# Performance work log

Hardware: AMD Instinct MI355X
Metric: run time of the kernel (lower is better)

## Reference

```python
"""Two layers of a chunk-causal hybrid streaming-encoder trunk.

Each layer: h = RMSNorm_pre(x); one combined input projection of h feeds three parallel
token mixers (A: chunked gMLP spatial gating, B: multi-head latent attention with a
decoupled rotary key, C: RG-LRU recurrence after a width-4 causal depthwise conv), each
multiplied by its own SiLU gate path, projected to D_MODEL, merged by per-channel sigmoid
gates (also columns of the combined projection), passed through one output projection,
RMSNorm_post, and added to the residual.

Input  x: (BATCH, SEQ, D_MODEL) float32.  Output: (BATCH, SEQ, D_MODEL).
All per-layer parameters are stacked along a leading DEPTH axis.
"""
import math
import jax, jax.numpy as jnp
from jax import lax
import numpy as np


D_MODEL = 1024
BATCH = 8
SEQ = 2048
DEPTH = 2

CHUNK = 64
EPS = 1e-6

GM_WIDTH = 1024
GM_GROUPS = 4
GM_BLOCK = 128

MLA_HEADS = 8
MLA_NOPE = 128
MLA_ROPE = 64
MLA_VDIM = 128
MLA_QK_DIM = MLA_NOPE + MLA_ROPE
MLA_Q_RANK = 384
MLA_KV_RANK = 256
MLA_WIDTH = MLA_HEADS * MLA_VDIM
ROPE_THETA = 10000.0
Q_BLOCK = 128

LRU_WIDTH = 1280
LRU_BLOCKS = 16
LRU_BW = LRU_WIDTH // LRU_BLOCKS
LRU_C = 8.0
CONV_W = 4

IN_SIZES = (GM_WIDTH, GM_WIDTH, GM_WIDTH, MLA_Q_RANK, MLA_KV_RANK, MLA_ROPE, MLA_WIDTH,
            LRU_WIDTH, LRU_WIDTH, D_MODEL, D_MODEL, D_MODEL)
N_IN = sum(IN_SIZES)


def _split_points():
    return [int(s) for s in np.cumsum(IN_SIZES)[:-1]]


def rmsnorm(x, g):
    xf = x.astype(jnp.float32)
    y = xf * lax.rsqrt(jnp.mean(xf * xf, axis=-1, keepdims=True) + EPS)
    return (y * g.astype(jnp.float32)).astype(x.dtype)


def layernorm(x, g, b):
    xf = x.astype(jnp.float32)
    mu = jnp.mean(xf, axis=-1, keepdims=True)
    var = jnp.mean(jnp.square(xf - mu), axis=-1, keepdims=True)
    y = (xf - mu) * lax.rsqrt(var + EPS)
    return (y * g.astype(jnp.float32) + b.astype(jnp.float32)).astype(x.dtype)


def rope(t, cos, sin):
    half = t.shape[-1] // 2
    t1, t2 = t[..., :half], t[..., half:]
    return jnp.concatenate([t1 * cos - t2 * sin, t2 * cos + t1 * sin], axis=-1)


def gmlp_spatial(u, v, ln_g, ln_b, ws, bs):
    B, S, _ = v.shape
    v = layernorm(v, ln_g, ln_b)
    vb = v.reshape(B, S // GM_BLOCK, GM_BLOCK, GM_GROUPS, GM_WIDTH // GM_GROUPS)
    idx = jnp.arange(GM_BLOCK)
    mask = (idx[None, :] // CHUNK) <= (idx[:, None] // CHUNK)
    ws_m = jnp.where(mask[None], ws, jnp.zeros_like(ws))
    sv = jnp.einsum('gij,bnjgc->bnigc', ws_m, vb) + bs.T[None, None, :, :, None]
    return u * sv.reshape(B, S, GM_WIDTH)


def mla_attention(c_q, c_kv, k_rope_in, q_norm_g, w_uq, kv_norm_g, w_ukv):
    B, S, _ = c_q.shape
    H = MLA_HEADS
    q = (rmsnorm(c_q, q_norm_g) @ w_uq).reshape(B, S, H, MLA_QK_DIM)
    kv = (rmsnorm(c_kv, kv_norm_g) @ w_ukv).reshape(B, S, H, MLA_NOPE + MLA_VDIM)
    q_nope, q_rope = q[..., :MLA_NOPE], q[..., MLA_NOPE:]
    k_nope, v = kv[..., :MLA_NOPE], kv[..., MLA_NOPE:]

    pos = jnp.arange(S, dtype=jnp.float32)
    inv_freq = ROPE_THETA ** (-jnp.arange(0, MLA_ROPE, 2, dtype=jnp.float32) / MLA_ROPE)
    ang = pos[:, None] * inv_freq[None, :]
    cos = jnp.cos(ang).astype(q.dtype)
    sin = jnp.sin(ang).astype(q.dtype)
    q_rope = rope(q_rope, cos[None, :, None, :], sin[None, :, None, :])
    k_rope = rope(k_rope_in, cos[None], sin[None])

    q = jnp.concatenate([q_nope, q_rope], axis=-1)
    k = jnp.concatenate([k_nope, jnp.broadcast_to(k_rope[:, :, None, :], (B, S, H, MLA_ROPE))], axis=-1)
    scale = 1.0 / math.sqrt(MLA_QK_DIM)
    nb = S // Q_BLOCK
    qb = q.reshape(B, nb, Q_BLOCK, H, MLA_QK_DIM).transpose(1, 0, 2, 3, 4)
    key_chunk = jnp.arange(S) // CHUNK

    def one_block(args):
        qi, bi = args
        s = jnp.einsum('bqhd,bkhd->bhqk', qi, k).astype(jnp.float32) * scale
        q_chunk = (bi * Q_BLOCK + jnp.arange(Q_BLOCK)) // CHUNK
        mask = key_chunk[None, :] <= q_chunk[:, None]
        s = jnp.where(mask[None, None], s, -1e30)
        p = jax.nn.softmax(s, axis=-1).astype(v.dtype)
        return jnp.einsum('bhqk,bkhd->bqhd', p, v)

    o = lax.map(one_block, (qb, jnp.arange(nb)))
    return o.transpose(1, 0, 2, 3, 4).reshape(B, S, MLA_WIDTH)


def rg_lru(x_c, conv_w, conv_b, w_a, b_a, w_x, b_x, lam):
    B, S, C = x_c.shape
    xc = lax.conv_general_dilated(
        x_c, conv_w[:, None, :].astype(x_c.dtype), window_strides=(1,), padding=[(CONV_W - 1, 0)],
        dimension_numbers=('NWC', 'WIO', 'NWC'), feature_group_count=C) + conv_b
    xb = xc.reshape(B, S, LRU_BLOCKS, LRU_BW)
    r = jax.nn.sigmoid(jnp.einsum('bshi,hij->bshj', xb, w_a).reshape(B, S, C) + b_a)
    i = jax.nn.sigmoid(jnp.einsum('bshi,hij->bshj', xb, w_x).reshape(B, S, C) + b_x)
    rf = r.astype(jnp.float32)
    log_a = -LRU_C * rf * jax.nn.softplus(-lam.astype(jnp.float32))
    a = jnp.exp(log_a)
    mult = jnp.sqrt(jnp.maximum(1.0 - jnp.exp(2.0 * log_a), 0.0))
    bterm = mult * (i.astype(jnp.float32) * xc.astype(jnp.float32))

    def combine(e1, e2):
        a1, b1 = e1
        a2, b2 = e2
        return a1 * a2, a2 * b1 + b2

    _, h = lax.associative_scan(combine, (a, bterm), axis=1)
    return h.astype(x_c.dtype)


def setup_inputs(seed: int = 0) -> dict:
    key = jax.random.key(seed)
    ks = iter(jax.random.split(key, 32))
    L, D = DEPTH, D_MODEL

    def nrm(shape, scale):
        return jax.random.normal(next(ks), shape, jnp.float32) * scale

    def gain(shape):
        return 1.0 + nrm(shape, 0.02)

    a_init = jax.random.uniform(next(ks), (L, LRU_WIDTH), jnp.float32, 0.9, 0.999)
    s = a_init ** (1.0 / LRU_C)
    lam = jnp.log(s) - jnp.log1p(-s)

    return {
        "x": nrm((BATCH, SEQ, D), 1.0),
        "pre_norm_g": gain((L, D)),
        "w_in": nrm((L, D, N_IN), D ** -0.5),
        "gm_ln_g": gain((L, GM_WIDTH)),
        "gm_ln_b": nrm((L, GM_WIDTH), 0.02),
        "gm_ws": nrm((L, GM_GROUPS, GM_BLOCK, GM_BLOCK), GM_BLOCK ** -0.5),
        "gm_bs": 1.0 + nrm((L, GM_GROUPS, GM_BLOCK), 0.02),
        "mla_q_norm_g": gain((L, MLA_Q_RANK)),
        "mla_w_uq": nrm((L, MLA_Q_RANK, MLA_HEADS * MLA_QK_DIM), MLA_Q_RANK ** -0.5),
        "mla_kv_norm_g": gain((L, MLA_KV_RANK)),
        "mla_w_ukv": nrm((L, MLA_KV_RANK, MLA_HEADS * (MLA_NOPE + MLA_VDIM)), MLA_KV_RANK ** -0.5),
        "lru_conv_w": nrm((L, CONV_W, LRU_WIDTH), CONV_W ** -0.5),
        "lru_conv_b": nrm((L, LRU_WIDTH), 0.01),
        "lru_w_a": nrm((L, LRU_BLOCKS, LRU_BW, LRU_BW), LRU_BW ** -0.5),
        "lru_b_a": nrm((L, LRU_WIDTH), 0.01),
        "lru_w_x": nrm((L, LRU_BLOCKS, LRU_BW, LRU_BW), LRU_BW ** -0.5),
        "lru_b_x": nrm((L, LRU_WIDTH), 0.01),
        "lru_lambda": lam,
        "w_proj_a": nrm((L, GM_WIDTH, D), GM_WIDTH ** -0.5),
        "w_proj_b": nrm((L, MLA_WIDTH, D), MLA_WIDTH ** -0.5),
        "w_proj_c": nrm((L, LRU_WIDTH, D), LRU_WIDTH ** -0.5),
        "w_out": nrm((L, D, D), D ** -0.5),
        "post_norm_g": gain((L, D)),
    }


def reference(x, pre_norm_g, w_in, gm_ln_g, gm_ln_b, gm_ws, gm_bs, mla_q_norm_g, mla_w_uq,
              mla_kv_norm_g, mla_w_ukv, lru_conv_w, lru_conv_b, lru_w_a, lru_b_a, lru_w_x,
              lru_b_x, lru_lambda, w_proj_a, w_proj_b, w_proj_c, w_out, post_norm_g):
    cuts = _split_points()
    for l in range(DEPTH):
        h = rmsnorm(x, pre_norm_g[l])
        proj = h @ w_in[l]
        (u, v, z_a, c_q, c_kv, k_rope, z_b, x_c, z_c,
         g_a, g_b, g_c) = jnp.split(proj, cuts, axis=-1)

        y_a = gmlp_spatial(u, v, gm_ln_g[l], gm_ln_b[l], gm_ws[l], gm_bs[l]) * jax.nn.silu(z_a)
        y_b = mla_attention(c_q, c_kv, k_rope, mla_q_norm_g[l], mla_w_uq[l],
                            mla_kv_norm_g[l], mla_w_ukv[l]) * jax.nn.silu(z_b)
        y_c = rg_lru(x_c, lru_conv_w[l], lru_conv_b[l], lru_w_a[l], lru_b_a[l],
                     lru_w_x[l], lru_b_x[l], lru_lambda[l]) * jax.nn.silu(z_c)

        merged = (jax.nn.sigmoid(g_a) * (y_a @ w_proj_a[l])
                  + jax.nn.sigmoid(g_b) * (y_b @ w_proj_b[l])
                  + jax.nn.sigmoid(g_c) * (y_c @ w_proj_c[l]))
        x = x + rmsnorm(merged @ w_out[l], post_norm_g[l])
    return x
```

## Files before the change

kernel.hip:

```cpp
#define MK_PROBE 0
#include <hip/hip_runtime.h>
#include <cstdio>
#include <cstdint>

#define LAS __attribute__((address_space(3)))
#define GAS __attribute__((address_space(1)))
typedef unsigned short bf16_t;
typedef short bf16x8 __attribute__((ext_vector_type(8)));
typedef short s16x4 __attribute__((ext_vector_type(4)));
typedef float f32x2 __attribute__((ext_vector_type(2)));
typedef float f32x4 __attribute__((ext_vector_type(4)));
typedef float f32x16 __attribute__((ext_vector_type(16)));
typedef unsigned u32x2 __attribute__((ext_vector_type(2)));
typedef unsigned u32x4 __attribute__((ext_vector_type(4)));
typedef __bf16 bf16x2_t __attribute__((ext_vector_type(2)));

__device__ __forceinline__ unsigned pk_bf16(float lo, float hi) { f32x2 v = {lo, hi}; bf16x2_t b = __builtin_convertvector(v, bf16x2_t); return __builtin_bit_cast(unsigned, b); }
__device__ __forceinline__ float bf_lo(unsigned w) { return __uint_as_float(w << 16); }
__device__ __forceinline__ float bf_hi(unsigned w) { return __uint_as_float(w & 0xffff0000u); }
__device__ __forceinline__ float bf1(bf16_t h) { return __uint_as_float(((unsigned)h) << 16); }
__device__ __forceinline__ bf16_t f2bf(float f) { return (bf16_t)(pk_bf16(f, 0.f) & 0xffffu); }
__device__ __forceinline__ float fsigmoid(float x) { return __builtin_amdgcn_rcpf(1.f + __expf(-x)); }
__device__ __forceinline__ float fsilu(float x) { return x * __builtin_amdgcn_rcpf(1.f + __expf(-x)); }
template <int XM> __device__ __forceinline__ float sx(float v) { return __int_as_float(__builtin_amdgcn_ds_swizzle(__float_as_int(v), (XM << 10) | 0x1f)); }
__device__ __forceinline__ float xsum32(float v) { auto rr = __builtin_amdgcn_permlane32_swap(__float_as_uint(v), __float_as_uint(v), false, false); return __uint_as_float(rr[0]) + __uint_as_float(rr[1]); }
__device__ __forceinline__ float wave_sum(float v) { v += sx<1>(v); v += sx<2>(v); v += sx<4>(v); v += sx<8>(v); v += sx<16>(v); return xsum32(v); }
#define LDS_WAIT() asm volatile("s_waitcnt lgkmcnt(0)" ::: "memory")
#define VM_WAIT() asm volatile("s_waitcnt vmcnt(0)" ::: "memory")

namespace g8 {
constexpr int BM = 256, BK = 64, HALF = 128, HTB = HALF * BK * 2, STAGE_BYTES = 8 * HTB, NXCD = 8, WGM = 8;
__host__ __device__ __forceinline__ int lds_byte(int r, int c) { const int st = (r >> 4) * 2 + (c >> 5), rr = r & 15, cc = c & 31, ob = rr * 64 + cc * 2; return st * 1024 + (ob ^ (((ob >> 9) & 1) << 5)); }
__host__ __device__ __forceinline__ void stage_rc(int b, int& R, int& C) { const int st = b / 1024, sb = b % 1024, swz = sb ^ (((sb >> 9) & 1) << 5); R = (st >> 1) * 16 + swz / 64; C = (st & 1) * 32 + (swz % 64) / 2; }
__host__ __device__ __forceinline__ int perm32(int rho) { const int n = rho >> 4, i = rho & 15; return 8 * (i >> 2) + 4 * n + (i & 3); }

struct UnitD { const char* A; const char* B; int nt, pm, pn, kind; };
constexpr int KEEP_ACC = 0x100;

struct TileOrder {
    int nM, nN, nwg, G, c;
    __device__ void init(int nM_, int nN_, int G_, int c_) { nM = nM_; nN = nN_; nwg = nM * nN; G = G_; c = c_; }
    __device__ bool tile(int i, int& pm, int& pn) const {
        const long L = (long)i * G + c; if (L >= nwg) return false;
        int wgid = (int)L; { const int q = nwg / NXCD, r = nwg % NXCD, xcd = wgid % NXCD, off = wgid / NXCD; wgid = (xcd < r ? xcd * (q + 1) : r * (q + 1) + (xcd - r) * q) + off; }
        const int nig = WGM * nN, gid = wgid / nig, fm = gid * WGM, gsz = (nM - fm) < WGM ? (nM - fm) : WGM;
        pm = fm + ((wgid % nig) % gsz); pn = (wgid % nig) / gsz; return true;
    }
};

template <class Sched, class Epi>
__device__ __forceinline__ void gemm_stream(LAS unsigned char* lds, int tid_in, const unsigned lda, const unsigned ldb, const Sched& S, const Epi& E) {
    int tid_ = tid_in; asm volatile("" : "+v"(tid_));
    const int tid = tid_, wid = __builtin_amdgcn_readfirstlane(tid >> 6), lane = tid & 63, wr = wid >> 2, wc = wid & 3, fr = lane & 15, fq = lane >> 4;
    unsigned voffA[2], voffB[2];
#pragma unroll
    for (int i = 0; i < 2; ++i) { int R, C; stage_rc(tid * 16 + i * 8192, R, C); const int Rb = (R & ~31) + perm32(R & 31);
        voffA[i] = (unsigned)R * lda + (unsigned)C * 2u; voffB[i] = (unsigned)Rb * ldb + (unsigned)C * 2u; }
    const size_t kstep = (size_t)(BK * 2);
    const size_t hstepA = (size_t)HALF * lda, hstepB = (size_t)HALF * ldb;
    const unsigned ldsw = (unsigned)wid * 1024u;
    const int aoff = lds_byte(wr * 64 + fr, fq * 8), boff = lds_byte(wc * 32 + fr, fq * 8);
#define G8_SA(b, h) (((b) * 2 + (h)) * HTB)
#define G8_SB(b, h) ((4 + (b) * 2 + (h)) * HTB)
#define G8_STAGE(bufoff, gbase, voff) do { _Pragma("unroll") for (int _i = 0; _i < 2; ++_i) \
        __builtin_amdgcn_global_load_lds((const unsigned*)((const char*)(gbase) + (voff)[_i]), (LAS unsigned*)(lds + (bufoff) + ldsw + _i * 8192), 16, 0, 0); } while (0)
#define G8_LDA(dst, b, h) do { _Pragma("unroll") for (int m = 0; m < 4; ++m) _Pragma("unroll") for (int k = 0; k < 2; ++k) dst[m][k] = *(const LAS bf16x8*)(lds + G8_SA(b, h) + aoff + m * 2048 + k * 1024); } while (0)
#define G8_LDB(dst, b, h) do { _Pragma("unroll") for (int n = 0; n < 2; ++n) _Pragma("unroll") for (int k = 0; k < 2; ++k) dst[n][k] = *(const LAS bf16x8*)(lds + G8_SB(b, h) + boff + n * 2048 + k * 1024); } while (0)
#define G8_MMA(ai, bj, At, Bt) do { __builtin_amdgcn_s_setprio(1); _Pragma("unroll") for (int m = 0; m < 4; ++m) _Pragma("unroll") for (int n = 0; n < 2; ++n) _Pragma("unroll") for (int k = 0; k < 2; ++k) \
        acc[ai][bj][m][n] = __builtin_amdgcn_mfma_f32_16x16x32_bf16(Bt[n][k], At[m][k], acc[ai][bj][m][n], 0, 0, 0); __builtin_amdgcn_s_setprio(0); } while (0)
#define G8_WAIT_V(n) asm volatile("s_waitcnt vmcnt(" #n ")" ::: "memory")
#define G8_WAIT_L(n) asm volatile("s_waitcnt lgkmcnt(" #n ")" ::: "memory")
#define G8_BAR __builtin_amdgcn_s_barrier()
#define G8_SCHED __builtin_amdgcn_sched_barrier(0)
    UnitD cur, nxt; int ui = 0;
    if (!S.next(0, cur)) return;
    f32x4 acc[2][2][4][2];
#pragma unroll
    for (int a = 0; a < 2; ++a)
#pragma unroll
        for (int b = 0; b < 2; ++b)
#pragma unroll
            for (int m = 0; m < 4; ++m)
#pragma unroll
                for (int n = 0; n < 2; ++n) acc[a][b][m][n] = (f32x4){0.f, 0.f, 0.f, 0.f};
    bf16x8 At[4][2], B0[2][2], B1[2][2];
    const char* cA = cur.A; const char* cB = cur.B;
    G8_STAGE(G8_SB(0, 0), cB, voffB); G8_STAGE(G8_SB(0, 1), cB + hstepB, voffB); G8_STAGE(G8_SA(0, 0), cA, voffA); G8_STAGE(G8_SA(0, 1), cA + hstepA, voffA);
    if (wr == 1) G8_BAR;
    G8_WAIT_V(2); G8_BAR;
    G8_STAGE(G8_SB(1, 0), cB + kstep, voffB); G8_STAGE(G8_SA(1, 0), cA + kstep, voffA); G8_STAGE(G8_SB(1, 1), cB + hstepB + kstep, voffB);
    G8_WAIT_V(6); G8_BAR;
    for (;;) {
        const bool has_next = S.next(ui + 1, nxt);
        const char* nA = has_next ? nxt.A : cA; const char* nB = has_next ? nxt.B : cB;
        const int nt = cur.nt;
        for (int t = 0; t < nt; t += 2) {
            const bool last = (t == nt - 2);
            const char* a1 = cA + (size_t)(t + 1) * kstep;
            const char* a2 = last ? nA : cA + (size_t)(t + 2) * kstep; const char* b2 = last ? nB : cB + (size_t)(t + 2) * kstep;
            const char* a3 = a2 + kstep; const char* b3 = b2 + kstep;
            G8_LDB(B0, 0, 0); G8_LDB(B1, 0, 1); G8_SCHED; G8_LDA(At, 0, 0); G8_STAGE(G8_SA(1, 1), a1 + hstepA, voffA);
            G8_WAIT_V(8); G8_WAIT_L(0); G8_BAR; G8_MMA(0, 0, At, B0); G8_MMA(0, 1, At, B1); G8_BAR; G8_SCHED;
            G8_LDA(At, 0, 1); G8_STAGE(G8_SB(0, 0), b2, voffB); G8_STAGE(G8_SB(0, 1), b2 + hstepB, voffB); G8_STAGE(G8_SA(0, 0), a2, voffA);
            G8_WAIT_V(8); G8_WAIT_L(0); G8_BAR; G8_MMA(1, 0, At, B0); G8_MMA(1, 1, At, B1); G8_BAR; G8_SCHED;
            G8_LDB(B0, 1, 0); G8_LDB(B1, 1, 1); G8_SCHED; G8_LDA(At, 1, 0); G8_STAGE(G8_SA(0, 1), a2 + hstepA, voffA);
            G8_WAIT_V(8); G8_WAIT_L(0); G8_BAR; G8_MMA(0, 0, At, B0); G8_MMA(0, 1, At, B1); G8_BAR; G8_SCHED;
            G8_LDA(At, 1, 1); G8_STAGE(G8_SB(1, 0), b3, voffB); G8_STAGE(G8_SB(1, 1), b3 + hstepB, voffB); G8_STAGE(G8_SA(1, 0), a3, voffA);
            G8_WAIT_V(8); G8_WAIT_L(0); G8_BAR; G8_MMA(1, 0, At, B0); G8_MMA(1, 1, At, B1); G8_BAR; G8_SCHED;
        }
        if (wr == 0) G8_BAR;
        { UnitD eu = cur; int fr_ = fr, fq_ = fq; asm volatile("" : "+s"(eu.pm), "+s"(eu.pn), "+v"(fr_), "+v"(fq_)); E(acc, eu, wr, wc, fr_, fq_); }
        if (!has_next) break;
        if (!(cur.kind & KEEP_ACC)) {
#pragma unroll
            for (int a = 0; a < 2; ++a)
#pragma unroll
                for (int b = 0; b < 2; ++b)
#pragma unroll
                    for (int m = 0; m < 4; ++m)
#pragma unroll
                        for (int n = 0; n < 2; ++n) acc[a][b][m][n] = (f32x4){0.f, 0.f, 0.f, 0.f};
        }
        cur = nxt; cA = nA; cB = nB; ++ui;
        if (wr == 1) G8_BAR;
    }
    G8_WAIT_V(0);
    G8_BAR;
#undef G8_SA
#undef G8_SB
#undef G8_STAGE
#undef G8_LDA
#undef G8_LDB
#undef G8_MMA
#undef G8_WAIT_V
#undef G8_WAIT_L
#undef G8_BAR
#undef G8_SCHED
}
}

#define XB_TMO      128
#define XB_XCNT(j)  (256  + 64 * (j))
#define XB_XSUB(j)  (1280 + 64 * (j))
#define XB_XGEN(j)  (2304 + 64 * (j))
#define XB_TOP      3328
#define XB_TOPGEN   3392
#define XCD_BAR_WORDS 3456
#define XB_SPIN_CAP (1u << 18)
__device__ __forceinline__ unsigned xb_ld(unsigned* p)              { return __hip_atomic_load(p, __ATOMIC_RELAXED, __HIP_MEMORY_SCOPE_AGENT); }
__device__ __forceinline__ unsigned xb_add(unsigned* p, unsigned v) { return __hip_atomic_fetch_add(p, v, __ATOMIC_RELAXED, __HIP_MEMORY_SCOPE_AGENT); }
__device__ __forceinline__ unsigned xb_xcc_id() { return (unsigned)__builtin_amdgcn_s_getreg((3 << 11) | 20) & 0xFu; }
#define XB_SPIN(cond, bar) do { unsigned _sp = 0; while (cond) { __builtin_amdgcn_s_sleep(1); \
    if ((++_sp & 255u) == 0u) { if (xb_ld(&(bar)[XB_TMO])) break; if (_sp > XB_SPIN_CAP) { atomicAdd(&(bar)[XB_TMO], 1u); break; } } } } while (0)
struct XcdBarrier { unsigned* bar; unsigned x; volatile LAS unsigned* st; };
__device__ __forceinline__ XcdBarrier xcd_barrier_post(unsigned* bar, volatile LAS unsigned* st) {
    XcdBarrier b; b.bar = bar; b.x = xb_xcc_id(); b.st = st;
    if (threadIdx.x == 0) (void)xb_add(&bar[XB_XCNT(b.x)], 1u);
    return b;
}
__device__ __forceinline__ void xcd_barrier_complete(unsigned* bar, unsigned x, unsigned& nloc, unsigned& nx) {
    const unsigned G = gridDim.x * gridDim.y * gridDim.z;
    unsigned sum, cnt, mine, sp = 0u;
    for (;;) {
        sum = 0u; cnt = 0u; mine = 0u;
#pragma unroll
        for (unsigned j = 0; j < 16; ++j) { const unsigned c = xb_ld(&bar[XB_XCNT(j)]); sum += c; cnt += (c > 0u) ? 1u : 0u; mine = (j == x) ? c : mine; }
        if (sum == G) break;
        __builtin_amdgcn_s_sleep(1);
        if ((++sp & 255u) == 0u) { if (xb_ld(&bar[XB_TMO])) break; if (sp > XB_SPIN_CAP) { atomicAdd(&bar[XB_TMO], 1u); break; } }
    }
    nloc = mine > 0u ? mine : 1u; nx = cnt > 0u ? cnt : 1u;
}
__device__ __forceinline__ void xcd_barrier(const XcdBarrier& b) {
    asm volatile("s_waitcnt vmcnt(0)" ::: "memory");
    __syncthreads();
    if (threadIdx.x == 0) {
        unsigned* bar = b.bar; unsigned bx = b.x; asm volatile("" : "+s"(bar), "+s"(bx));
        __builtin_amdgcn_s_waitcnt(0);
        unsigned nloc = b.st[0], nx = b.st[1];
        if (nloc == 0u) { xcd_barrier_complete(bar, bx, nloc, nx); b.st[0] = nloc; b.st[1] = nx; }
// ... 2 lines not shown
        if (old + 1u == (gen + 1u) * nloc) {
            __builtin_amdgcn_fence(__ATOMIC_RELEASE, "agent");
            asm volatile("s_waitcnt vmcnt(0)" ::: "memory");
            const unsigned og = xb_add(&bar[XB_TOP], 1u);
            const unsigned tg = og / nx;
            if (og + 1u == (tg + 1u) * nx) xb_add(&bar[XB_TOPGEN], 1u);
            else XB_SPIN(xb_ld(&bar[XB_TOPGEN]) == tg, bar);
            __builtin_amdgcn_fence(__ATOMIC_ACQUIRE, "agent");
            xb_add(&bar[XB_XGEN(bx)], 1u);
            asm volatile("s_waitcnt vmcnt(0)" ::: "memory");
        } else {
            XB_SPIN(xb_ld(&bar[XB_XGEN(bx)]) == gen, bar);
            __builtin_amdgcn_fence(__ATOMIC_ACQUIRE, "agent");
            asm volatile("s_waitcnt vmcnt(0)" ::: "memory");
        }
    }
    __syncthreads();
}
constexpr int T = 16384, DM = 1024, SEQ = 2048, NBATCH = 8, DEPTH = 2, N_IN = 10432;
constexpr int NWAVES = 8;
constexpr float EPS = 1e-6f;
constexpr size_t MiB = 1u << 20;
constexpr size_t WS_CTL = 0, CTL_ZERO_BYTES = 64 * 1024;
constexpr size_t WS_WB = 1 * MiB;
constexpr size_t WB_W1T = 0;
constexpr size_t WB_W2T = WB_W1T + (size_t)4352 * 1024 * 2;
constexpr size_t WB_WQT = WB_W2T + (size_t)6144 * 1024 * 2;
constexpr size_t WB_WKVT = WB_WQT + (size_t)1536 * 384 * 2;
constexpr size_t WB_WPT = WB_WKVT + (size_t)2048 * 384 * 2;
constexpr size_t WB_WOT = WB_WPT + (size_t)1024 * 3328 * 2;
constexpr size_t WB_END = WB_WOT + (size_t)1024 * 1024 * 2;
static_assert(WB_END <= 32 * MiB, "weights region");
constexpr size_t WS_H = 33 * MiB;
constexpr size_t WS_Y = 65 * MiB;
constexpr int YLD = 3328;
constexpr size_t WS_BIG = 169 * MiB;
constexpr size_t WS_MISC = WS_BIG;
constexpr size_t WS_XC = WS_MISC + 24 * MiB;
constexpr size_t WS_Q = WS_XC + 40 * MiB;
constexpr size_t WS_VV = WS_Q + 48 * MiB;
constexpr size_t WS_KR = WS_VV + 32 * MiB;
constexpr size_t WS_V1 = WS_BIG;
constexpr size_t WS_G = WS_V1 + 32 * MiB;
constexpr size_t WS_O = WS_BIG;
constexpr size_t WS_SMALL = 315 * MiB;
constexpr size_t WS_SLAB = WS_SMALL;
constexpr size_t WS_AGG = WS_SLAB + 1536 * 1024;
constexpr size_t WS_ROPE = WS_AGG + 2560 * 1024;
constexpr size_t WS_LW = WS_ROPE + 512 * 1024;
constexpr size_t WS_GMW = WS_LW + 480 * 1024;
constexpr size_t WS_LCT = WS_GMW + 128 * 1024;
constexpr size_t WS_END = WS_LCT + 64 * 1024;
static_assert(WS_KR + 2 * MiB <= WS_SMALL && WS_G + 96 * MiB <= WS_SMALL && WS_END <= 326 * MiB, "d_ws map");
constexpr int CW_BAR = 1024;
static_assert((CW_BAR + XCD_BAR_WORDS) * 4 <= (int)CTL_ZERO_BYTES, "ctl");
constexpr int RING_BYTES = 131072, MISC_OFF = RING_BYTES + 320, LDS_BYTES = 147456;

enum { I_X = 0, I_PRE_G, I_W_IN, I_GM_LN_G, I_GM_LN_B, I_GM_WS, I_GM_BS, I_QN_G, I_W_UQ, I_KVN_G, I_W_UKV, I_CONV_W, I_CONV_B, I_W_A, I_B_A, I_W_X, I_B_X, I_LAM,
       I_W_PA, I_W_PB, I_W_PC, I_W_OUT, I_POST_G, N_INPUTS };
struct Args { const float* in[N_INPUTS]; float* out; unsigned char* ws; int ph_lo, ph_hi, probe, pad; };

struct Frame { LAS unsigned char* lds; int wave, vcu, G; };
__device__ __forceinline__ int lane_id() { int l; asm volatile("v_mbcnt_lo_u32_b32 %0, -1, 0\n\tv_mbcnt_hi_u32_b32 %0, -1, %0" : "=v"(l)); return l; }

__device__ __forceinline__ float softplus_neg(float x) { const float e = __expf(-x);
    const float p = e * (1.f - e * (0.5f - e * (0.33333334f - e * (0.25f - e * (0.2f - e * (0.16666667f - e * (0.14285715f - e * 0.125f)))))));
    return (e < 0.2f) ? p : __logf(1.f + e); }
struct MapW1 { __device__ __forceinline__ int operator()(int j) const {
    if (j < 384) return 3072 + j; if (j < 640) return 3456 + (j - 384); if (j < 704) { const int jj = j - 640, g = jj >> 3, e = jj & 7; return 3712 + (e < 4 ? 4 * g + e : 32 + 4 * g + (e - 4)); } if (j < 768) return -1;
    if (j < 2048) return 4800 + (j - 768); if (j < 3328) return 6080 + (j - 2048); return 3776 + (j - 3328); } };
struct MapW2 { __device__ __forceinline__ int operator()(int j) const {
    if (j < 2048) { const int tl = j >> 8, lc = j & 255; return (lc < 128) ? (128 * tl + lc) : (2048 + 128 * tl + (lc - 128)); }
    if (j < 3072) return 1024 + (j - 2048); return 7360 + (j - 3072); } };
struct MapQ { __device__ __forceinline__ int operator()(int j) const {
    if (j < 1024) { const int hd = j >> 7, d = j & 127; return hd * 192 + d; }
    const int jj = j - 1024, hh = jj >> 6, w = jj & 63, g = w >> 3, e = w & 7; return hh * 192 + (e < 4 ? 128 + 4 * g + e : 160 + 4 * g + (e - 4)); } };
struct MapId { __device__ __forceinline__ int operator()(int j) const { return j; } };

template <class Map>
__device__ __forceinline__ void tr_item(const float* W, int ldw, int nkb  , bf16_t* WT, int ldt, const Map map, const float* kscale, LAS float* scr, int item, int lane) {
    const int kb = item % nkb, nb = item / nkb, k0 = 64 * kb, n0 = 32 * nb;
    const int nn = lane & 31; const int sc = map(n0 + nn);
    float wv[32];
    const float* wp = W + (size_t)(k0 + (lane >> 5)) * ldw + (sc >= 0 ? sc : 0);
#pragma unroll
    for (int i = 0; i < 32; ++i) wv[i] = (sc >= 0) ? wp[(size_t)(2 * i) * ldw] : 0.f;
#pragma unroll
    for (int i = 0; i < 32; ++i) { const int kk = 2 * i + (lane >> 5); float v = wv[i]; if (kscale) v *= kscale[k0 + kk]; scr[kk * 33 + nn] = v; }
    LDS_WAIT(); asm volatile("" ::: "memory");
    const int c = lane & 7;
#pragma unroll
    for (int j = 0; j < 4; ++j) { const int n = (lane >> 3) + 8 * j; const LAS float* s = scr + (8 * c) * 33 + n;
        u32x4 o; o.x = pk_bf16(s[0 * 33], s[1 * 33]); o.y = pk_bf16(s[2 * 33], s[3 * 33]); o.z = pk_bf16(s[4 * 33], s[5 * 33]); o.w = pk_bf16(s[6 * 33], s[7 * 33]);
        *(u32x4*)(WT + (size_t)(n0 + n) * ldt + k0 + 8 * c) = o; }
    LDS_WAIT(); asm volatile("" ::: "memory");
}

__device__ __forceinline__ void convert_weights(const Frame& F, const Args& a, unsigned char* ws, int l) {
    const int lane = lane_id();
    LAS float* scr = (LAS float*)(F.lds + F.wave * 16384);
    const int gw = F.vcu * NWAVES + F.wave, NGW = F.G * NWAVES;
    unsigned char* wb = ws + WS_WB;
    constexpr int I1 = 16 * (4352 / 32), I2 = 16 * (6144 / 32), IQ = 6 * (1536 / 32), IKV = 4 * (2048 / 32), IPA = 16 * 32, IPB = 16 * 32, IPC = 20 * 32, IO = 16 * 32;
    constexpr int NITEMS = I1 + I2 + IQ + IKV + IPA + IPB + IPC + IO;
    const float* w_in = a.in[I_W_IN] + (size_t)l * 1024 * N_IN;
    for (int it = gw; it < NITEMS; it += NGW) {
// ... 156 lines not shown
    bf16_t* y; bf16_t* v1; bf16_t* g; float* vslab;
    __device__ __forceinline__ void operator()(f32x4 (&acc)[2][2][4][2], const UnitD& u, int wr, int wc, int fr, int fq) const {
        const int pn = u.pn, rowp = wr * 64 + fr, lc = wc * 32 + 8 * fq;
#pragma unroll
        for (int ai = 0; ai < 2; ++ai)
#pragma unroll
            for (int m = 0; m < 4; ++m) { const size_t r = (size_t)u.pm * 256 + rowp + ai * 128 + m * 16;
                if (pn < 8) { const f32x4 u0 = acc[ai][0][m][0], u1 = acc[ai][0][m][1], z0 = acc[ai][1][m][0], z1 = acc[ai][1][m][1];
                    u32x4 w; w.x = pk_bf16(u0.x * fsilu(z0.x), u0.y * fsilu(z0.y)); w.y = pk_bf16(u0.z * fsilu(z0.z), u0.w * fsilu(z0.w));
                    w.z = pk_bf16(u1.x * fsilu(z1.x), u1.y * fsilu(z1.y)); w.w = pk_bf16(u1.z * fsilu(z1.z), u1.w * fsilu(z1.w));
                    *(u32x4*)(y + r * YLD + 128 * pn + lc) = w; }
                else {
#pragma unroll
                    for (int bj = 0; bj < 2; ++bj) { f32x4 v0 = acc[ai][bj][m][0], v1_ = acc[ai][bj][m][1]; bf16_t* p;
                        if (pn < 12) { p = v1 + r * 1024 + 256 * (pn - 8) + 128 * bj + lc;
                            float s1 = (v0.x + v0.y) + (v0.z + v0.w) + (v1_.x + v1_.y) + (v1_.z + v1_.w);
                            float s2 = (v0.x * v0.x + v0.y * v0.y) + (v0.z * v0.z + v0.w * v0.w) + (v1_.x * v1_.x + v1_.y * v1_.y) + (v1_.z * v1_.z + v1_.w * v1_.w);
                            s1 += sx<16>(s1); s1 = xsum32(s1); s2 += sx<16>(s2); s2 = xsum32(s2);
                            if (fq == 0) *(f32x2*)(vslab + r * 64 + (((pn - 8) * 2 + bj) * 4 + wc) * 2) = (f32x2){s1, s2}; }
                        else { p = g + r * 3072 + 256 * (pn - 12) + 128 * bj + lc;
                            v0.x = fsigmoid(v0.x); v0.y = fsigmoid(v0.y); v0.z = fsigmoid(v0.z); v0.w = fsigmoid(v0.w); v1_.x = fsigmoid(v1_.x); v1_.y = fsigmoid(v1_.y); v1_.z = fsigmoid(v1_.z); v1_.w = fsigmoid(v1_.w); }
                        u32x4 w; w.x = pk_bf16(v0.x, v0.y); w.y = pk_bf16(v0.z, v0.w); w.z = pk_bf16(v1_.x, v1_.y); w.w = pk_bf16(v1_.z, v1_.w); *(u32x4*)p = w; } } }
    }
};

struct SchedF {
    g8::TileOrder ord; const char* A; const char* B;
    __device__ __forceinline__ bool next(int i, UnitD& u) const { if (i >= 3) return false; int pm, pn; if (!ord.tile(0, pm, pn)) return false;
        const size_t ko = (i == 0) ? 0 : (i == 1 ? 1024 * 2 : 2048 * 2);
        u.A = A + (size_t)pm * 256 * (YLD * 2) + ko; u.B = B + (size_t)pn * 256 * (YLD * 2) + ko; u.nt = (i == 2) ? 20 : 16; u.pm = pm; u.pn = pn; u.kind = (i < 2) ? (i | g8::KEEP_ACC) : i; return true; }
};
struct EpiF {
    const bf16_t* g; bf16_t* merged;
    __device__ __forceinline__ void operator()(f32x4 (&acc)[2][2][4][2], const UnitD& u, int wr, int wc, int fr, int fq) const {
        const int seg = u.kind & 3, rowp = wr * 64 + fr, lc = wc * 32 + 8 * fq;
#pragma unroll
        for (int ai = 0; ai < 2; ++ai)
#pragma unroll
            for (int m = 0; m < 4; ++m) { const size_t r = (size_t)u.pm * 256 + rowp + ai * 128 + m * 16;
#pragma unroll
                for (int bj = 0; bj < 2; ++bj) { const int col = 256 * u.pn + 128 * bj + lc; const bf16_t* gp = g + r * 3072 + seg * 1024 + col;
                    const u32x4 a = *(const u32x4*)gp; f32x4 f0, f1;
                    f0.x = bf_lo(a.x); f0.y = bf_hi(a.x); f0.z = bf_lo(a.y); f0.w = bf_hi(a.y); f1.x = bf_lo(a.z); f1.y = bf_hi(a.z); f1.z = bf_lo(a.w); f1.w = bf_hi(a.w);
                    if (seg < 2) { const u32x4 b = *(const u32x4*)(gp + 1024);
                        f0.x *= __builtin_amdgcn_rcpf(bf_lo(b.x)); f0.y *= __builtin_amdgcn_rcpf(bf_hi(b.x)); f0.z *= __builtin_amdgcn_rcpf(bf_lo(b.y)); f0.w *= __builtin_amdgcn_rcpf(bf_hi(b.y));
                        f1.x *= __builtin_amdgcn_rcpf(bf_lo(b.z)); f1.y *= __builtin_amdgcn_rcpf(bf_hi(b.z)); f1.z *= __builtin_amdgcn_rcpf(bf_lo(b.w)); f1.w *= __builtin_amdgcn_rcpf(bf_hi(b.w));
                        acc[ai][bj][m][0] *= f0; acc[ai][bj][m][1] *= f1; }
                    else { const f32x4 v0 = acc[ai][bj][m][0] * f0, v1 = acc[ai][bj][m][1] * f1;
                        u32x4 w; w.x = pk_bf16(v0.x, v0.y); w.y = pk_bf16(v0.z, v0.w); w.z = pk_bf16(v1.x, v1.y); w.w = pk_bf16(v1.z, v1.w);
                        *(u32x4*)(merged + r * 1024 + col) = w; } } }
    }
};

struct SchedG {
    g8::TileOrder ord; const char* A; const char* B;
    __device__ __forceinline__ bool next(int i, UnitD& u) const { int pm, pn; if (!ord.tile(i, pm, pn)) return false;
        u.A = A + (size_t)pm * 256 * 2048; u.B = B + (size_t)pn * 256 * 2048; u.nt = 16; u.pm = pm; u.pn = pn; u.kind = 0; return true; }
};
struct EpiG {
    bf16_t* o;
    __device__ __forceinline__ void operator()(f32x4 (&acc)[2][2][4][2], const UnitD& u, int wr, int wc, int fr, int fq) const {
        const int rowp = wr * 64 + fr, lc = wc * 32 + 8 * fq;
#pragma unroll
        for (int ai = 0; ai < 2; ++ai)
#pragma unroll
            for (int m = 0; m < 4; ++m) { bf16_t* p = o + ((size_t)u.pm * 256 + rowp + ai * 128 + m * 16) * 1024 + 256 * u.pn + lc;
#pragma unroll
                for (int bj = 0; bj < 2; ++bj) { const f32x4 v0 = acc[ai][bj][m][0], v1 = acc[ai][bj][m][1];
                    u32x4 w; w.x = pk_bf16(v0.x, v0.y); w.y = pk_bf16(v0.z, v0.w); w.z = pk_bf16(v1.x, v1.y); w.w = pk_bf16(v1.z, v1.w); *(u32x4*)(p + bj * 128) = w; } }
    }
};
typedef float f32x2v __attribute__((ext_vector_type(2)));

constexpr int LRU_HIN_OFF = RING_BYTES + 1024;
template <int PASS>
__device__ __forceinline__ void lru_item(const Frame& F, const Args& a, const unsigned char* ws, const bool nostore, int l, int item, const bf16_t* xcb, bf16_t* y, float* agg) {
    const int b = item >> 5, k = item & 31; const size_t r0 = (size_t)b * SEQ + (size_t)k * 64;
    int lane_ = lane_id(); asm volatile("" : "+v"(lane_));
    const int lane = lane_, cl = lane & 15, kg = lane >> 4;
    LAS unsigned char* xt = F.lds + F.wave * 16384;
    const bf16_t* lwa = (const bf16_t*)(ws + WS_LW); const bf16_t* lwx = lwa + 16 * 80 * 96;
    const float* lct = (const float*)(ws + WS_LCT);
    LAS float* hin_l = (LAS float*)(F.lds + LRU_HIN_OFF);
    if (PASS == 2) {
        for (int c = F.wave * 64 + lane; c < 1280; c += 512) { const float* ag = agg + ((size_t)b * 32 * 1280 + c) * 2; float h = 0.f;
#pragma unroll 8
            for (int j = 0; j < k; ++j) { const f32x2v ab = *(const f32x2v*)(ag + (size_t)j * 2560); h = ab.x * h + ab.y; }
            hin_l[c] = h; }
        LDS_WAIT(); __syncthreads();
    }
#pragma unroll 1
    for (int bi = 0; bi < 2; ++bi) {
        const int blk = 2 * F.wave + bi;
        {
            u32x4 xch[11]; int ln = lane; asm volatile("" : "+v"(ln));
            const bf16_t* xbase = xcb + (r0 - 3) * 1280 + blk * 80;
#pragma unroll
            for (int i = 0; i < 11; ++i) { const int idx = ln + 64 * i; const int row = idx / 10, ch = idx - row * 10; xch[i] = (u32x4){0u, 0u, 0u, 0u};
                if (idx < 670 && !(k == 0 && row < 3)) xch[i] = *(const u32x4*)(xbase + (unsigned)(row * 1280 + ch * 8)); }
#pragma unroll
            for (int i = 0; i < 11; ++i) { const int idx = ln + 64 * i; const int row = idx / 10, ch = idx - row * 10; if (idx < 670) *(LAS u32x4*)(xt + row * 208 + ch * 16) = xch[i]; }
            LAS u32x4* z = (LAS u32x4*)(xt + (lane + 3) * 208 + 160); z[0] = (u32x4){0u, 0u, 0u, 0u}; z[1] = (u32x4){0u, 0u, 0u, 0u};
        }
        LDS_WAIT(); asm volatile("" ::: "memory");
#pragma unroll
        for (int ct = 0; ct < 5; ++ct) { const int c = blk * 80 + 16 * ct + cl; const f32x4 cw = *(const f32x4*)(lct + c * 8); const float cb = lct[c * 8 + 4];
            float xv[4][7];
#pragma unroll
            for (int rt = 0; rt < 4; ++rt)
#pragma unroll
                for (int j = 0; j < 7; ++j) xv[rt][j] = bf1(*(const LAS bf16_t*)(xt + (16 * rt + 4 * kg + j) * 208 + (16 * ct + cl) * 2));
            asm volatile("" ::: "memory");
#pragma unroll
            for (int rt = 0; rt < 4; ++rt)
#pragma unroll
                for (int e = 0; e < 4; ++e) { const float v = cb + cw.x * xv[rt][e] + cw.y * xv[rt][e + 1] + cw.z * xv[rt][e + 2] + cw.w * xv[rt][e + 3];
                    *(LAS bf16_t*)(xt + (16 * rt + 4 * kg + e + 3) * 208 + (16 * ct + cl) * 2) = f2bf(v); }
            asm volatile("" ::: "memory"); }
        LDS_WAIT(); asm volatile("" ::: "memory");
        bf16x8 af[4][3];
#pragma unroll
        for (int rt = 0; rt < 4; ++rt)
#pragma unroll
// ... 477 lines not shown
        SEAM(0);
    }
#pragma nounroll
    for (int l = 0; l < DEPTH; ++l) {
        const int pb = 1 + 8 * l;
        if (IN(pb + 0)) {
            { const bool nostore = false; (void)nostore;
            PHASE_PTRS
            SchedA S; S.ord.init(64, 16, Fp.G, bid); S.A = (const char*)Hb; S.B = (const char*)(wb + WB_W1T);
            EpiA E{MISCb, XCb, Yb, SLAB, KRb, CS, SN};
            g8::gemm_stream(Fp.lds, Fp.wave * 64 + lane_id(), 2048u, 2048u, S, E);
            }
            SEAM(pb + 0);
        }
        if (IN(pb + 1)) {
            { const bool nostore = false; (void)nostore;
            PHASE_PTRS
            { SchedZ SZ; SZ.v = Fp.vcu; SZ.A = (const char*)Hb; SZ.B = (const char*)(wb + WB_W1T); EpiA EZ{MISCb, XCb, Yb, SLAB, KRb, CS, SN};
              g8::gemm_stream(Fp.lds, Fp.wave * 64 + lane_id(), 2048u, 2048u, SZ, EZ); }
            SchedQKV S; S.v = Fp.vcu; S.misc = (const char*)MISCb; S.wq = (const char*)(wb + WB_WQT); S.wkv = (const char*)(wb + WB_WKVT);
            EpiQKV E{Qb, Yb, VVb, SLAB, CS, SN};
            g8::gemm_stream(Fp.lds, Fp.wave * 64 + lane_id(), 1536u, 768u, S, E);
            phaseB_lru(Fp, ws, (unsigned*)(ws + WS_CTL), nostore, l, XCb, Yb, AGG);
            }
            SEAM(pb + 1);
        }
        if (IN(pb + 2)) {
            { const bool nostore = false; (void)nostore;
            PHASE_PTRS
            phaseC_att(Fp, nostore, Qb, Yb, VVb, KRb);
            }
            SEAM(pb + 2);
        }
        if (IN(pb + 3)) {
            { const bool nostore = false; (void)nostore;
            PHASE_PTRS
            SchedD S; S.ord.init(64, 24, Fp.G, bid); S.A = (const char*)Hb; S.B = (const char*)(wb + WB_W2T);
            EpiD E{Yb, V1b, Gb, SLAB};
            g8::gemm_stream(Fp.lds, Fp.wave * 64 + lane_id(), 2048u, 2048u, S, E);
            }
            SEAM(pb + 3);
        }
        if (IN(pb + 4)) {
            { const bool nostore = false; (void)nostore;
            PHASE_PTRS
            phaseE(Fp, la, ws, nostore, l, V1b, Yb, SLAB);
            }
            SEAM(pb + 4);
        }
        if (IN(pb + 5)) {
            { const bool nostore = false; (void)nostore;
            PHASE_PTRS
            SchedF S; S.ord.init(64, 4, Fp.G, bid); S.A = (const char*)Yb; S.B = (const char*)(wb + WB_WPT);
            EpiF E{Gb, Hb};
            g8::gemm_stream(Fp.lds, Fp.wave * 64 + lane_id(), (unsigned)(YLD * 2), (unsigned)(YLD * 2), S, E);
            }
            SEAM(pb + 5);
        }
        if (IN(pb + 6)) {
            { const bool nostore = false; (void)nostore;
            PHASE_PTRS
            SchedG S; S.ord.init(64, 4, Fp.G, bid); S.A = (const char*)Hb; S.B = (const char*)(wb + WB_WOT);
            EpiG E{Ob};
            g8::gemm_stream(Fp.lds, Fp.wave * 64 + lane_id(), 2048u, 2048u, S, E);
            }
            SEAM(pb + 6);
        }
        if (IN(pb + 7)) {
            { const bool nostore = false; (void)nostore;
            PHASE_PTRS
            const float* xin = (l == 0) ? la.in[I_X] : la.out;
            norm_rows(Fp, nostore, xin, Ob, la.in[I_POST_G] + l * DM, la.out, (l + 1 < DEPTH) ? la.in[I_PRE_G] + (l + 1) * DM : nullptr, Hb);
            if (l + 1 < DEPTH) convert_weights(Fp, la, ws, l + 1);
            }
            SEAM(pb + 7);
        }
    }
#undef IN
#undef SEAM
}

#ifndef MK_PROBE
#define MK_PROBE 0
#endif
static int mk_setup(size_t ws_size) {
    static int grid = 0;
    if (grid == 0) {
        if (ws_size < WS_END) { fprintf(stderr, "kernel_launch: workspace too small: %zu < %zu\n", ws_size, (size_t)WS_END); grid = -1; return grid; }
        int dev = 0, cus = 0, per_cu = 0;
        if (hipGetDevice(&dev) != hipSuccess || hipDeviceGetAttribute(&cus, hipDeviceAttributeMultiprocessorCount, dev) != hipSuccess) { grid = -1; return grid; }
        if (hipFuncSetAttribute((const void*)mk_fwd, hipFuncAttributeMaxDynamicSharedMemorySize, LDS_BYTES) != hipSuccess) { fprintf(stderr, "kernel_launch: hipFuncSetAttribute failed\n"); grid = -1; return grid; }
        if (hipOccupancyMaxActiveBlocksPerMultiprocessor(&per_cu, (const void*)mk_fwd, NWAVES * 64, LDS_BYTES) != hipSuccess || per_cu < 1)
            fprintf(stderr, "kernel_launch: occupancy query reports %d blocks/CU\n", per_cu);
        (void)hipGetLastError();
        grid = cus;
        if (grid != 256) fprintf(stderr, "kernel_launch: note: %d CUs (tile schedules assume 256)\n", grid);
    }
    return grid;
}
static void mk_launch(void* const* d_in, void* d_out, void* d_ws, hipStream_t stream, int grid, int lo, int hi) {
    Args a{};
    for (int i = 0; i < N_INPUTS; ++i) a.in[i] = (const float*)d_in[i];
    a.out = (float*)d_out; a.ws = (unsigned char*)d_ws; a.ph_lo = lo; a.ph_hi = hi; a.probe = MK_PROBE; a.pad = 0;
    hipLaunchKernelGGL(mk_fwd, dim3(grid), dim3(NWAVES * 64), LDS_BYTES, stream, a);
}
extern "C" void kernel_launch(void* const* d_in, const int* in_sizes, int n_in, void* d_out, int out_size, void* d_ws, size_t ws_size, hipStream_t stream) {
    const int grid = mk_setup(ws_size); if (grid < 0) return;
    hipMemsetAsync((char*)d_ws + WS_CTL, 0, CTL_ZERO_BYTES, stream);
#if MK_PER_PHASE
    for (int ph = 0; ph < N_PHASES; ++ph) mk_launch(d_in, d_out, d_ws, stream, grid, ph, ph + 1);
#else
    mk_launch(d_in, d_out, d_ws, stream, grid, 0, N_PHASES);
#endif
}
```

Before: 1.743 ms.

## Fuse post-RMSNorm, residual add and next pre-norm into output GEMM epilogue

The output projection GEMM now assigns exactly one 256x256 tile per workgroup and, after draining the pipeline, computes row sum-of-squares partials. It exchanges those partials across the four column tiles of each row block through global slots and an atomic counter spin-wait, then applies post-RMSNorm, the residual add and the next layer's pre-RMSNorm directly in registers. This removes the separate norm_rows phase, a grid barrier and the bf16 round trip of the GEMM output. In exchange it relies on all 256 tiles being co-resident, since workgroups spin on each other's counters, and it drops the final seam on the last layer.

Result: no change. 1.710 ms (-1.9%).

```diff
diff --git a/kernel.hip b/kernel.hip
--- a/kernel.hip
+++ b/kernel.hip
@@ -48,7 +48,7 @@
     }
 };
 
-template <class Sched, class Epi>
+template <bool AFTER_DRAIN = false, class Sched, class Epi>
 __device__ __forceinline__ void gemm_stream(LAS unsigned char* lds, int tid_in, const unsigned lda, const unsigned ldb, const Sched& S, const Epi& E) {
     int tid_ = tid_in; asm volatile("" : "+v"(tid_));
     const int tid = tid_, wid = __builtin_amdgcn_readfirstlane(tid >> 6), lane = tid & 63, wr = wid >> 2, wc = wid & 3, fr = lane & 15, fq = lane >> 4;
@@ -109,7 +109,7 @@
             G8_WAIT_V(8); G8_WAIT_L(0); G8_BAR; G8_MMA(1, 0, At, B0); G8_MMA(1, 1, At, B1); G8_BAR; G8_SCHED;
         }
         if (wr == 0) G8_BAR;
-        { UnitD eu = cur; int fr_ = fr, fq_ = fq; asm volatile("" : "+s"(eu.pm), "+s"(eu.pn), "+v"(fr_), "+v"(fq_)); E(acc, eu, wr, wc, fr_, fq_); }
+        if constexpr (!AFTER_DRAIN) { UnitD eu = cur; int fr_ = fr, fq_ = fq; asm volatile("" : "+s"(eu.pm), "+s"(eu.pn), "+v"(fr_), "+v"(fq_)); E(acc, eu, wr, wc, fr_, fq_); }
         if (!has_next) break;
         if (!(cur.kind & KEEP_ACC)) {
 #pragma unroll
@@ -126,6 +126,8 @@
     }
     G8_WAIT_V(0);
     G8_BAR;
+    if constexpr (AFTER_DRAIN) {
+        UnitD eu = cur; int fr_ = fr, fq_ = fq, ln_ = lane; asm volatile("" : "+s"(eu.pm), "+s"(eu.pn), "+v"(fr_), "+v"(fq_), "+v"(ln_)); E.fused(acc, eu, wr, wc, fr_, fq_, lds, wid, ln_); }
 #undef G8_SA
 #undef G8_SB
 #undef G8_STAGE
@@ -234,6 +236,7 @@
 constexpr size_t WS_LCT = WS_GMW + 128 * 1024;
 constexpr size_t WS_END = WS_LCT + 64 * 1024;
 static_assert(WS_KR + 2 * MiB <= WS_SMALL && WS_G + 96 * MiB <= WS_SMALL && WS_END <= 326 * MiB, "d_ws map");
+constexpr int CW_NORM = 12288;
 constexpr int CW_BAR = 1024;
 static_assert((CW_BAR + XCD_BAR_WORDS) * 4 <= (int)CTL_ZERO_BYTES, "ctl");
 constexpr int RING_BYTES = 131072, MISC_OFF = RING_BYTES + 320, LDS_BYTES = 147456;
@@ -496,23 +499,69 @@
     }
 };
 
-struct SchedG {
-    g8::TileOrder ord; const char* A; const char* B;
-    __device__ __forceinline__ bool next(int i, UnitD& u) const { int pm, pn; if (!ord.tile(i, pm, pn)) return false;
+struct SchedG1 {
+    int v; const char* A; const char* B;
+    __device__ __forceinline__ bool next(int i, UnitD& u) const { if (i > 0 || v >= 256) return false; const int pm = v >> 2, pn = v & 3;
         u.A = A + (size_t)pm * 256 * 2048; u.B = B + (size_t)pn * 256 * 2048; u.nt = 16; u.pm = pm; u.pn = pn; u.kind = 0; return true; }
 };
-struct EpiG {
-    bf16_t* o;
-    __device__ __forceinline__ void operator()(f32x4 (&acc)[2][2][4][2], const UnitD& u, int wr, int wc, int fr, int fq) const {
-        const int rowp = wr * 64 + fr, lc = wc * 32 + 8 * fq;
+struct EpiNorm {
+    const float* xin; float* xout; bf16_t* h; const float* g_post; const float* g_pre;
+    float* slots; unsigned* cnt;
+    __device__ __forceinline__ void exchange(const f32x4 (&v)[2][2][4][2], int pm, int pn, int wr, int wc, int fr, int fq, LAS unsigned char* lds, int wid, int lane, float* sl, unsigned* cn) const {
+        LAS float* P = (LAS float*)lds; LAS float* S = (LAS float*)(lds + 4096);
 #pragma unroll
         for (int ai = 0; ai < 2; ++ai)
 #pragma unroll
-            for (int m = 0; m < 4; ++m) { bf16_t* p = o + ((size_t)u.pm * 256 + rowp + ai * 128 + m * 16) * 1024 + 256 * u.pn + lc;
-#pragma unroll
-                for (int bj = 0; bj < 2; ++bj) { const f32x4 v0 = acc[ai][bj][m][0], v1 = acc[ai][bj][m][1];
-                    u32x4 w; w.x = pk_bf16(v0.x, v0.y); w.y = pk_bf16(v0.z, v0.w); w.z = pk_bf16(v1.x, v1.y); w.w = pk_bf16(v1.z, v1.w); *(u32x4*)(p + bj * 128) = w; } }
-    }
+            for (int m = 0; m < 4; ++m) { float s = 0.f;
+#pragma unroll
+                for (int bj = 0; bj < 2; ++bj)
+#pragma unroll
+                    for (int n = 0; n < 2; ++n) { const f32x4 x = v[ai][bj][m][n]; s += (x.x * x.x + x.y * x.y) + (x.z * x.z + x.w * x.w); }
+                s += sx<16>(s); s = xsum32(s);
+                if (fq == 0) P[(ai * 128 + wr * 64 + m * 16 + fr) * 4 + wc] = s; }
+        asm volatile("s_waitcnt lgkmcnt(0)" ::: "memory"); __builtin_amdgcn_s_barrier(); asm volatile("" ::: "memory");
+        const int row = wid * 32 + (lane & 31);
+        if (lane < 32) { const f32x4 p4 = *(const LAS f32x4*)(P + row * 4); const float tot = (p4.x + p4.y) + (p4.z + p4.w);
+            __hip_atomic_store((unsigned*)sl + ((size_t)pm * 256 + row) * 4 + pn, __float_as_uint(tot), __ATOMIC_RELAXED, __HIP_MEMORY_SCOPE_AGENT); }
+        asm volatile("s_waitcnt vmcnt(0)" ::: "memory");
+        if (lane == 0) __hip_atomic_fetch_add(cn, 1u, __ATOMIC_RELAXED, __HIP_MEMORY_SCOPE_AGENT);
+        if (wid == 0) { for (unsigned sp = 0; sp < (1u << 20); ++sp) { if ((unsigned)__builtin_amdgcn_readfirstlane(__hip_atomic_load(cn, __ATOMIC_RELAXED, __HIP_MEMORY_SCOPE_AGENT)) >= 32u) break; __builtin_amdgcn_s_sleep(2); } }
+        asm volatile("s_waitcnt vmcnt(0) lgkmcnt(0)" ::: "memory"); __builtin_amdgcn_s_barrier(); asm volatile("" ::: "memory");
+        if (lane < 32) { const unsigned* sp4 = (const unsigned*)sl + ((size_t)pm * 256 + row) * 4; float tot = 0.f;
+#pragma unroll
+            for (int t = 0; t < 4; ++t) tot += __uint_as_float(__hip_atomic_load(sp4 + t, __ATOMIC_RELAXED, __HIP_MEMORY_SCOPE_AGENT));
+            S[row] = rsqrtf(tot * (1.f / 1024.f) + EPS); }
+        asm volatile("s_waitcnt lgkmcnt(0)" ::: "memory"); __builtin_amdgcn_s_barrier(); asm volatile("" ::: "memory");
+    }
+    __device__ __forceinline__ void fused(f32x4 (&acc)[2][2][4][2], const UnitD& u, int wr, int wc, int fr, int fq, LAS unsigned char* lds, int wid, int lane) const {
+        const LAS float* S = (const LAS float*)(lds + 4096);
+        const int lc = wc * 32 + 8 * fq, col0 = 256 * u.pn + lc;
+        exchange(acc, u.pm, u.pn, wr, wc, fr, fq, lds, wid, lane, slots, cnt + u.pm * 16);
+#pragma unroll
+        for (int ai = 0; ai < 2; ++ai)
+#pragma unroll
+            for (int m = 0; m < 4; ++m) { const int r = ai * 128 + wr * 64 + m * 16 + fr; const float rs = S[r]; const size_t off = ((size_t)u.pm * 256 + r) * 1024 + col0;
+#pragma unroll
+                for (int bj = 0; bj < 2; ++bj) { const f32x4 x0 = *(const f32x4*)(xin + off + bj * 128), x1 = *(const f32x4*)(xin + off + bj * 128 + 4);
+                    const f32x4 g0 = *(const f32x4*)(g_post + col0 + bj * 128), g1 = *(const f32x4*)(g_post + col0 + bj * 128 + 4);
+                    const f32x4 y0 = x0 + acc[ai][bj][m][0] * rs * g0, y1 = x1 + acc[ai][bj][m][1] * rs * g1;
+                    acc[ai][bj][m][0] = y0; acc[ai][bj][m][1] = y1;
+                    *(f32x4*)(xout + off + bj * 128) = y0; *(f32x4*)(xout + off + bj * 128 + 4) = y1; }
+                if (m & 1) asm volatile("" ::: "memory"); }
+        if (g_pre) {
+            exchange(acc, u.pm, u.pn, wr, wc, fr, fq, lds, wid, lane, slots + (size_t)T * 4, cnt + 64 * 16 + u.pm * 16);
+#pragma unroll
+            for (int ai = 0; ai < 2; ++ai)
+#pragma unroll
+                for (int m = 0; m < 4; ++m) { const int r = ai * 128 + wr * 64 + m * 16 + fr; const float rs = S[r]; const size_t off = ((size_t)u.pm * 256 + r) * 1024 + col0;
+#pragma unroll
+                    for (int bj = 0; bj < 2; ++bj) { const f32x4 g0 = *(const f32x4*)(g_pre + col0 + bj * 128), g1 = *(const f32x4*)(g_pre + col0 + bj * 128 + 4);
+                        const f32x4 y0 = acc[ai][bj][m][0] * rs * g0, y1 = acc[ai][bj][m][1] * rs * g1;
+                        u32x4 w; w.x = pk_bf16(y0.x, y0.y); w.y = pk_bf16(y0.z, y0.w); w.z = pk_bf16(y1.x, y1.y); w.w = pk_bf16(y1.z, y1.w);
+                        *(u32x4*)(h + off + bj * 128) = w; } }
+        }
+    }
+    __device__ __forceinline__ void operator()(f32x4 (&)[2][2][4][2], const UnitD&, int, int, int, int) const {}
 };
 typedef float f32x2v __attribute__((ext_vector_type(2)));
 
@@ -1096,7 +1145,7 @@
             { const bool nostore = false; (void)nostore;
             PHASE_PTRS
             SchedF S; S.ord.init(64, 4, Fp.G, bid); S.A = (const char*)Yb; S.B = (const char*)(wb + WB_WPT);
-            EpiF E{Gb, Hb};
+            EpiF E{Gb, V1b};
             g8::gemm_stream(Fp.lds, Fp.wave * 64 + lane_id(), (unsigned)(YLD * 2), (unsigned)(YLD * 2), S, E);
             }
             SEAM(pb + 5);
@@ -1104,17 +1153,16 @@
         if (IN(pb + 6)) {
             { const bool nostore = false; (void)nostore;
             PHASE_PTRS
-            SchedG S; S.ord.init(64, 4, Fp.G, bid); S.A = (const char*)Hb; S.B = (const char*)(wb + WB_WOT);
-            EpiG E{Ob};
-            g8::gemm_stream(Fp.lds, Fp.wave * 64 + lane_id(), 2048u, 2048u, S, E);
+            SchedG1 S; S.v = Fp.vcu; S.A = (const char*)V1b; S.B = (const char*)(wb + WB_WOT);
+            const float* xin = (l == 0) ? la.in[I_X] : la.out;
+            EpiNorm E{xin, la.out, Hb, la.in[I_POST_G] + l * DM, (l + 1 < DEPTH) ? la.in[I_PRE_G] + (l + 1) * DM : nullptr, SLAB, (unsigned*)(ws + WS_CTL) + CW_NORM + l * 2048};
+            g8::gemm_stream<true>(Fp.lds, Fp.wave * 64 + lane_id(), 2048u, 2048u, S, E);
             }
-            SEAM(pb + 6);
-        }
-        if (IN(pb + 7)) {
+            if (l + 1 < DEPTH) SEAM(pb + 6);
+        }
+        if (IN(pb + 7) && l + 1 < DEPTH) {
             { const bool nostore = false; (void)nostore;
             PHASE_PTRS
-            const float* xin = (l == 0) ? la.in[I_X] : la.out;
-            norm_rows(Fp, nostore, xin, Ob, la.in[I_POST_G] + l * DM, la.out, (l + 1 < DEPTH) ? la.in[I_PRE_G] + (l + 1) * DM : nullptr, Hb);
             if (l + 1 < DEPTH) convert_weights(Fp, la, ws, l + 1);
             }
             SEAM(pb + 7);
```
